# Optimization experiments

Hardware: AMD Instinct MI355X
Metric: run time of the kernel (lower is better)

The kernel has to match this reference:

```python
import math
import jax, jax.numpy as jnp
from jax import lax

D_MODEL = 1024
BATCH = 16
SEQ = 256
DEPTH = 4
DEC_BATCH = 4
DEC_SEQ = 1024
PAST_LEN = 512

GRID_W = 64
N_MIXERS = 2
N_HYENA_LAYERS = (DEPTH + N_MIXERS - 1) // N_MIXERS
N_ATTN_LAYERS = DEPTH // N_MIXERS
HEAD_DIM = 128
N_HEADS = D_MODEL // HEAD_DIM
N_KV_HEADS = 2
GROUP = N_HEADS // N_KV_HEADS
QKV_DIM = (N_HEADS + 2 * N_KV_HEADS) * HEAD_DIM
Q_BLOCK = 128
ROPE_THETA = 10000.0
D_FF = ((8 * D_MODEL + 3 * 256 - 1) // (3 * 256)) * 256
N_BANDS = 16
FILTER_EMB = 1 + 2 * N_BANDS
FILTER_HIDDEN = 64
DECAY_TARGET = 1e-2
FAST_DECAY_PCT = 0.3
SLOW_DECAY_PCT = 1.5
MIN_DECAY = math.log(DECAY_TARGET) / SLOW_DECAY_PCT
MAX_DECAY = math.log(DECAY_TARGET) / FAST_DECAY_PCT
EPS = 1e-6


def rmsnorm(x, g):
    x32 = x.astype(jnp.float32)
    y = x32 * lax.rsqrt(jnp.mean(x32 * x32, axis=-1, keepdims=True) + EPS)
    return (y * g.astype(jnp.float32)).astype(x.dtype)


def adaln(cond, w, b):
    m = jax.nn.silu(cond) @ w + b
    return jnp.split(m[..., None, :], 6, axis=-1)


def modulate(x, g, shift, scale):
    return rmsnorm(x, g) * (1.0 + scale) + shift


def short_conv3(z, w, b):
    zp = jnp.pad(z, ((0, 0), (1, 1), (0, 0)))
    return zp[:, :-2] * w[0] + zp[:, 1:-1] * w[1] + zp[:, 2:] * w[2] + b


def hyena_filters(L, w1, b1, freq, w2, b2, w3):
    f32 = jnp.float32
    t = jnp.arange(L, dtype=f32) / L
    bands = jnp.arange(1, N_BANDS + 1, dtype=f32)
    ang = 2.0 * math.pi * t[:, None] * bands[None, :]
    feats = jnp.concatenate([t[:, None], jnp.cos(ang), jnp.sin(ang)], axis=-1)
    freq = freq.astype(f32)
    h = jnp.sin(freq[0] * (feats @ w1.astype(f32) + b1.astype(f32)))
    h = jnp.sin(freq[1] * (h @ w2.astype(f32) + b2.astype(f32)))
    h = h @ w3.astype(f32)
    deltas = jnp.abs(jnp.linspace(MIN_DECAY, MAX_DECAY, D_MODEL, dtype=f32))
    window = jnp.exp(-t[:, None] * deltas[None, :])
    h_f = h[:, :D_MODEL] * window
    h_b = h[:, D_MODEL:] * window * (jnp.arange(L) > 0).astype(f32)[:, None]
    norm = jnp.sqrt(jnp.sum(h_f * h_f + h_b * h_b, axis=0, keepdims=True) + EPS)
    return h_f / norm, h_b / norm


def bidir_long_conv(u, h_f, h_b, bias):
    L = u.shape[1]
    n = 2 * L
    u32 = u.astype(jnp.float32)
    Hf = jnp.fft.rfft(h_f, n=n, axis=0)
    Hb = jnp.fft.rfft(h_b, n=n, axis=0)
    y_f = jnp.fft.irfft(jnp.fft.rfft(u32, n=n, axis=1) * Hf, n=n, axis=1)[:, :L]
    y_b = jnp.flip(jnp.fft.irfft(jnp.fft.rfft(jnp.flip(u32, axis=1), n=n, axis=1) * Hb, n=n, axis=1)[:, :L], axis=1)
    return (y_f + y_b + u32 * bias.astype(jnp.float32)).astype(u.dtype)


def hyena_mixer(h, w_in, conv_w, conv_b, f_w1, f_b1, f_freq, f_w2, f_b2, f_w3, bias, w_out):
    L = h.shape[1]
    z = short_conv3(h @ w_in, conv_w, conv_b)
    x0, x1, v = jnp.split(z, 3, axis=-1)
    h_f, h_b = hyena_filters(L, f_w1, f_b1, f_freq, f_w2, f_b2, f_w3)
    y = x0 * bidir_long_conv(x1 * v, h_f, h_b, bias)
    return y @ w_out


def qkv_heads(h, w_qkv, q_g, k_g):
    B, T, _ = h.shape
    qkv = h @ w_qkv
    q = qkv[..., :N_HEADS * HEAD_DIM].reshape(B, T, N_HEADS, HEAD_DIM)
    k = qkv[..., N_HEADS * HEAD_DIM:(N_HEADS + N_KV_HEADS) * HEAD_DIM].reshape(B, T, N_KV_HEADS, HEAD_DIM)
    v = qkv[..., (N_HEADS + N_KV_HEADS) * HEAD_DIM:].reshape(B, T, N_KV_HEADS, HEAD_DIM)
    return rmsnorm(q, q_g), rmsnorm(k, k_g), v


def axial_rope_tables(T):
    ROWS = T // GRID_W
    row = jnp.repeat(jnp.arange(ROWS), GRID_W).astype(jnp.float32)
    col = jnp.tile(jnp.arange(GRID_W), ROWS).astype(jnp.float32)
    half = HEAD_DIM // 2
    freqs = ROPE_THETA ** (-jnp.arange(0, half, 2, dtype=jnp.float32) / half)
    ang = jnp.concatenate([row[:, None] * freqs[None, :], col[:, None] * freqs[None, :]], axis=-1)
    return jnp.cos(ang), jnp.sin(ang)


def apply_rope(x, cos, sin):
    B, T, H, Dh = x.shape
    xr = x.astype(jnp.float32).reshape(B, T, H, Dh // 2, 2)
    a, b = xr[..., 0], xr[..., 1]
    c = cos[None, :, None, :]
    s = sin[None, :, None, :]
    out = jnp.stack([a * c - b * s, a * s + b * c], axis=-1)
    return out.reshape(B, T, H, Dh).astype(x.dtype)


def block_attention(q, k, v):
    B, Tq, _, _ = q.shape
    nblk = Tq // Q_BLOCK
    scale = HEAD_DIM ** -0.5
    qb = q.reshape(B, nblk, Q_BLOCK, N_KV_HEADS, GROUP, HEAD_DIM).swapaxes(0, 1)
    k32 = k.astype(jnp.float32)

    def one_block(qblk):
        s = jnp.einsum('bqkgd,bskd->bkgqs', qblk.astype(jnp.float32), k32) * scale
        p = jax.nn.softmax(s, axis=-1)
        return jnp.einsum('bkgqs,bskd->bqkgd', p.astype(v.dtype), v)

    o = lax.map(one_block, qb)
    return o.swapaxes(0, 1).reshape(B, Tq, N_HEADS * HEAD_DIM)


def swiglu(h, wg, wu, wd):
    return (jax.nn.silu(h @ wg) * (h @ wu)) @ wd


def setup_inputs(seed: int = 0) -> dict:
    key = jax.random.key(seed)
    ks = jax.random.split(key, 32)
    f32 = jnp.float32

    def nrm(k, shape, s):
        return jax.random.normal(k, shape, f32) * s

    D = D_MODEL
    NH, NA = N_HYENA_LAYERS, N_ATTN_LAYERS
    return {
        "x_prompt": nrm(ks[0], (BATCH, SEQ, D), 1.0),
        "x_sample": nrm(ks[1], (DEC_BATCH, DEC_SEQ, D), 1.0),
        "cache_k": nrm(ks[2], (DEC_BATCH, NA, PAST_LEN, N_KV_HEADS, HEAD_DIM), 1.0),
        "cache_v": nrm(ks[3], (DEC_BATCH, NA, PAST_LEN, N_KV_HEADS, HEAD_DIM), 1.0),
        "c": nrm(ks[4], (DEC_BATCH, D), 1.0),
        "c_ctx": nrm(ks[5], (D,), 1.0),
        "mod_w": nrm(ks[6], (DEPTH, D, 6 * D), 0.5 * D ** -0.5),
        "mod_b": nrm(ks[7], (DEPTH, 6 * D), 0.02),
        "norm_mix": 1.0 + nrm(ks[8], (DEPTH, D), 0.02),
        "norm_ffn": 1.0 + nrm(ks[9], (DEPTH, D), 0.02),
        "hy_w_in": nrm(ks[10], (NH, D, 3 * D), D ** -0.5),
        "hy_conv_w": nrm(ks[11], (NH, 3, 3 * D), 3 ** -0.5),
        "hy_conv_b": nrm(ks[12], (NH, 3 * D), 0.02),
        "hy_f_w1": nrm(ks[13], (NH, FILTER_EMB, FILTER_HIDDEN), FILTER_EMB ** -0.5),
        "hy_f_b1": nrm(ks[14], (NH, FILTER_HIDDEN), 0.02),
        "hy_f_freq": 1.0 + nrm(ks[15], (NH, 2, FILTER_HIDDEN), 0.02),
        "hy_f_w2": nrm(ks[16], (NH, FILTER_HIDDEN, FILTER_HIDDEN), FILTER_HIDDEN ** -0.5),
        "hy_f_b2": nrm(ks[17], (NH, FILTER_HIDDEN), 0.02),
        "hy_f_w3": nrm(ks[18], (NH, FILTER_HIDDEN, 2 * D), FILTER_HIDDEN ** -0.5),
        "hy_bias": nrm(ks[19], (NH, D), 0.1),
        "hy_w_out": nrm(ks[20], (NH, D, D), D ** -0.5),
        "at_w_qkv": nrm(ks[21], (NA, D, QKV_DIM), D ** -0.5),
        "at_q_norm": 1.0 + nrm(ks[22], (NA, HEAD_DIM), 0.02),
        "at_k_norm": 1.0 + nrm(ks[23], (NA, HEAD_DIM), 0.02),
        "at_w_out": nrm(ks[24], (NA, N_HEADS * HEAD_DIM, D), (N_HEADS * HEAD_DIM) ** -0.5),
        "ffn_w_gate": nrm(ks[25], (DEPTH, D, D_FF), D ** -0.5),
        "ffn_w_up": nrm(ks[26], (DEPTH, D, D_FF), D ** -0.5),
        "ffn_w_down": nrm(ks[27], (DEPTH, D_FF, D), D_FF ** -0.5),
        "final_norm": 1.0 + nrm(ks[28], (D,), 0.02),
    }


def reference(x_prompt, x_sample, cache_k, cache_v, c, c_ctx,
              mod_w, mod_b, norm_mix, norm_ffn,
              hy_w_in, hy_conv_w, hy_conv_b, hy_f_w1, hy_f_b1, hy_f_freq, hy_f_w2, hy_f_b2, hy_f_w3,
              hy_bias, hy_w_out,
              at_w_qkv, at_q_norm, at_k_norm, at_w_out,
              ffn_w_gate, ffn_w_up, ffn_w_down, final_norm):
    y_p = x_prompt
    y_s = x_sample
    cos_s, sin_s = axial_rope_tables(y_s.shape[1])
    new_k_list, new_v_list = [], []

    for i in range(DEPTH):
        sh_p, sc_p, g_p, sh2_p, sc2_p, g2_p = adaln(c_ctx, mod_w[i], mod_b[i])
        sh_s, sc_s, g_s, sh2_s, sc2_s, g2_s = adaln(c, mod_w[i], mod_b[i])
        h_p = modulate(y_p, norm_mix[i], sh_p, sc_p)
        h_s = modulate(y_s, norm_mix[i], sh_s, sc_s)
        j = i // N_MIXERS
        if i % N_MIXERS == 0:
            hy = (hy_w_in[j], hy_conv_w[j], hy_conv_b[j], hy_f_w1[j], hy_f_b1[j], hy_f_freq[j],
                  hy_f_w2[j], hy_f_b2[j], hy_f_w3[j], hy_bias[j], hy_w_out[j])
            m_p = hyena_mixer(h_p, *hy)
            m_s = hyena_mixer(h_s, *hy)
        else:
            q_p, k_p, v_p = qkv_heads(h_p, at_w_qkv[j], at_q_norm[j], at_k_norm[j])
            new_k_list.append(k_p)
            new_v_list.append(v_p)
            m_p = block_attention(q_p, k_p, v_p) @ at_w_out[j]
            q_s, k_s, v_s = qkv_heads(h_s, at_w_qkv[j], at_q_norm[j], at_k_norm[j])
            q_s = apply_rope(q_s, cos_s, sin_s)
            k_s = apply_rope(k_s, cos_s, sin_s)
            k_all = jnp.concatenate([k_s, cache_k[:, j]], axis=1)
            v_all = jnp.concatenate([v_s, cache_v[:, j]], axis=1)
            m_s = block_attention(q_s, k_all, v_all) @ at_w_out[j]
        y_p = y_p + g_p * m_p
        y_s = y_s + g_s * m_s
        f_p = modulate(y_p, norm_ffn[i], sh2_p, sc2_p)
        f_s = modulate(y_s, norm_ffn[i], sh2_s, sc2_s)
        y_p = y_p + g2_p * swiglu(f_p, ffn_w_gate[i], ffn_w_up[i], ffn_w_down[i])
        y_s = y_s + g2_s * swiglu(f_s, ffn_w_gate[i], ffn_w_up[i], ffn_w_down[i])

    y_prompt = rmsnorm(y_p, final_norm)
    y_sample = rmsnorm(y_s, final_norm)
    new_k = jnp.stack(new_k_list, axis=1)
    new_v = jnp.stack(new_v_list, axis=1)
    return (y_prompt, y_sample, new_k, new_v)
```

## Files before the change

kernel.hip:

```cpp
#include <hip/hip_runtime.h>
#include <hip/hip_cooperative_groups.h>
#include <cstdio>
#include <cstdint>
namespace cg = cooperative_groups;

typedef unsigned short bf16_t;
typedef short bf16x8 __attribute__((ext_vector_type(8)));
typedef float f32x4 __attribute__((ext_vector_type(4)));
typedef unsigned u32x4 __attribute__((ext_vector_type(4)));
typedef float f32x16 __attribute__((ext_vector_type(16)));

constexpr int D = 1024, MTOK = 8192, NPR = 4096;
constexpr int DFF = 2816, QKVD = 1536;
constexpr float EPS = 1e-6f;
constexpr float MIN_DECAY = -3.0701134573253944f, MAX_DECAY = -15.350567286626972f;

constexpr size_t MiB = 1u << 20;
constexpr size_t WS_MOD = 1 * MiB, WS_MODP = 2 * MiB, WS_FSQP = 6 * MiB, WS_RNORM = 7 * MiB, WS_FILT = 8 * MiB;
constexpr size_t WS_WIN = 28 * MiB, WS_WHO = 40 * MiB, WS_WQKV = 44 * MiB, WS_WAO = 50 * MiB, WS_WGU = 54 * MiB, WS_WDN = 98 * MiB;
constexpr size_t WS_Y = 120 * MiB, WS_XN = 152 * MiB, WS_R = 168 * MiB;
constexpr size_t WS_ZT = WS_R, WS_YG = WS_R + 48 * MiB, WS_P1 = WS_R + 64 * MiB;
constexpr size_t WS_QKV = WS_R, WS_Q = WS_R + 24 * MiB, WS_KP = WS_R + 40 * MiB, WS_VP = WS_R + 42 * MiB, WS_O = WS_R + 44 * MiB;
constexpr size_t WS_H = WS_R;
constexpr size_t WS_KS = WS_R + 96 * MiB, WS_VS = WS_R + 102 * MiB, WS_FRG = WS_R + 108 * MiB, WS_END = WS_R + 130 * MiB;
// ... 35 lines not shown
struct TileDesc { const float* src; bf16_t* dst; int K, N, k0, n0, mode; };
constexpr int NT_WIN = 2 * 16 * 24, NT_WHO = 2 * 16 * 8, NT_WQKV = 2 * 16 * 12, NT_WAO = 2 * 16 * 8, NT_G = 4 * 16 * 22, NT_DN = 4 * 44 * 8;
constexpr int NT_CVT = NT_WIN + NT_WHO + NT_WQKV + NT_WAO + 2 * NT_G + NT_DN;
__device__ __forceinline__ TileDesc cvt_decode(const Params& p, int t) {
  TileDesc d;
  if (t < NT_WIN) { const int l = t / (16 * 24), r = t % (16 * 24); d.src = p.in[I_HWIN] + (size_t)l * D * 3072; d.dst = (bf16_t*)(p.ws + WS_WIN) + (size_t)l * 3072 * D; d.K = D; d.N = 3072; d.k0 = (r / 24) * 64; d.n0 = (r % 24) * 128; d.mode = 0; return d; }
  t -= NT_WIN;
  if (t < NT_WHO) { const int l = t / 128, r = t % 128; d.src = p.in[I_HWOUT] + (size_t)l * D * D; d.dst = (bf16_t*)(p.ws + WS_WHO) + (size_t)l * D * D; d.K = D; d.N = D; d.k0 = (r / 8) * 64; d.n0 = (r % 8) * 128; d.mode = 0; return d; }
  t -= NT_WHO;
  if (t < NT_WQKV) { const int l = t / (16 * 12), r = t % (16 * 12); d.src = p.in[I_WQKV] + (size_t)l * D * QKVD; d.dst = (bf16_t*)(p.ws + WS_WQKV) + (size_t)l * QKVD * D; d.K = D; d.N = QKVD; d.k0 = (r / 12) * 64; d.n0 = (r % 12) * 128; d.mode = 0; return d; }
  t -= NT_WQKV;
  if (t < NT_WAO) { const int l = t / 128, r = t % 128; d.src = p.in[I_WAO] + (size_t)l * D * D; d.dst = (bf16_t*)(p.ws + WS_WAO) + (size_t)l * D * D; d.K = D; d.N = D; d.k0 = (r / 8) * 64; d.n0 = (r % 8) * 128; d.mode = 0; return d; }
  t -= NT_WAO;
  if (t < 2 * NT_G) { const int up = t >= NT_G ? 1 : 0; t -= up * NT_G; const int l = t / (16 * 22), r = t % (16 * 22);
    d.src = p.in[up ? I_WU : I_WG] + (size_t)l * D * DFF; d.dst = (bf16_t*)(p.ws + WS_WGU) + (size_t)l * 2 * DFF * D; d.K = D; d.N = DFF; d.k0 = (r / 22) * 64; d.n0 = (r % 22) * 128; d.mode = 1 + up; return d; }
  t -= 2 * NT_G;
  { const int l = t / (44 * 8), r = t % (44 * 8); d.src = p.in[I_WD] + (size_t)l * DFF * D; d.dst = (bf16_t*)(p.ws + WS_WDN) + (size_t)l * D * DFF; d.K = DFF; d.N = D; d.k0 = (r / 8) * 64; d.n0 = (r % 8) * 128; d.mode = 0; return d; }
}
__device__ __forceinline__ void cvt_load(const TileDesc& d, int tid, f32x4 (&v)[4]) {
  const int r = tid >> 5, c4 = (tid & 31) * 4;
#pragma unroll
  for (int h = 0; h < 4; ++h) v[h] = *(const f32x4*)(d.src + (size_t)(d.k0 + r + 16 * h) * d.N + d.n0 + c4);
}
__device__ void cvt_all(const Params& p, float* tile  ) {
  const int tid = tidx(), G = gridDim.x;
  int t = blockIdx.x;
  if (t >= NT_CVT) return;
  TileDesc cur = cvt_decode(p, t);
  f32x4 v[4];
  cvt_load(cur, tid, v);
  for (;;) {
    __syncthreads();
    {
      const int r = tid >> 5, c4 = (tid & 31) * 4;
#pragma unroll
      for (int h = 0; h < 4; ++h) { float* q = tile + (r + 16 * h) * 129 + c4; q[0] = v[h][0]; q[1] = v[h][1]; q[2] = v[h][2]; q[3] = v[h][3]; }
    }
    const int tn = t + G; const bool has = tn < NT_CVT;
    TileDesc nx = cur;
    if (has) { nx = cvt_decode(p, tn); cvt_load(nx, tid, v); }
    __syncthreads();
    {
      const int n = tid >> 2, kc = (tid & 3) * 16;
      u32x4 w0, w1;
      w0.x = pack2(tile[(kc + 0) * 129 + n], tile[(kc + 1) * 129 + n]); w0.y = pack2(tile[(kc + 2) * 129 + n], tile[(kc + 3) * 129 + n]);
      w0.z = pack2(tile[(kc + 4) * 129 + n], tile[(kc + 5) * 129 + n]); w0.w = pack2(tile[(kc + 6) * 129 + n], tile[(kc + 7) * 129 + n]);
      w1.x = pack2(tile[(kc + 8) * 129 + n], tile[(kc + 9) * 129 + n]); w1.y = pack2(tile[(kc + 10) * 129 + n], tile[(kc + 11) * 129 + n]);
      w1.z = pack2(tile[(kc + 12) * 129 + n], tile[(kc + 13) * 129 + n]); w1.w = pack2(tile[(kc + 14) * 129 + n], tile[(kc + 15) * 129 + n]);
      const int ng = cur.n0 + n;
      const int row = cur.mode == 0 ? ng : ((ng >> 7) * 256 + (ng & 127) + (cur.mode == 2 ? 128 : 0));
      bf16_t* o = cur.dst + (size_t)row * cur.K + cur.k0 + kc;
      *(u32x4*)o = w0; *(u32x4*)(o + 8) = w1;
    }
    if (!has) break;
    cur = nx; t = tn;
  }
  __syncthreads();
}

constexpr int NT_MOD = 4 * 3 * 16;
__device__ void task_mod(const Params& p, int t, float* sl  ) {
  const int tid = tidx();
  const int l = t / 48, rem = t % 48, cb = rem / 16, kc = rem % 16;
  __syncthreads();
  if (tid < 320) {
    const int j = tid >> 6, k = kc * 64 + (tid & 63);
    const float x = j < 4 ? p.in[I_C][j * D + k] : p.in[I_CCTX][k];
    sl[tid] = silu_f(x);
  }
  __syncthreads();
  const int n = cb * 2048 + tid * 4;
  const float* w = p.in[I_MODW] + ((size_t)l * D + kc * 64) * 6144 + n;
  f32x4 a0 = {0.f, 0.f, 0.f, 0.f}, a1 = a0, a2 = a0, a3 = a0, a4 = a0;
#pragma unroll 8
  for (int k = 0; k < 64; ++k) {
    const f32x4 wv = *(const f32x4*)(w + (size_t)k * 6144);
    a0 += wv * sl[k]; a1 += wv * sl[64 + k]; a2 += wv * sl[128 + k]; a3 += wv * sl[192 + k]; a4 += wv * sl[256 + k];
  }
  float* o = (float*)(p.ws + WS_ZT) + ((size_t)(kc * 4 + l) * 5) * 6144 + n;
  *(f32x4*)o = a0; *(f32x4*)(o + 6144) = a1; *(f32x4*)(o + 2 * 6144) = a2; *(f32x4*)(o + 3 * 6144) = a3; *(f32x4*)(o + 4 * 6144) = a4;
}

constexpr int NT_FILT = 320;
__device__ void task_filt(const Params& p, int t, float* h1  , float* h2  ) {
  const int tid = tidx(), lane = tid & 63, wid = __builtin_amdgcn_readfirstlane(tid >> 6);
  const int combo = t >> 3, nchunk = t & 7;
  const int j = combo / 20, r = combo % 20;
  const int lsel = r < 4 ? 0 : 1, tchunk = r < 4 ? r : r - 4, L = lsel ? 1024 : 256;
  const int tt = lane, tpos = tchunk * 64 + tt;
  const float tn = (float)tpos / (float)L;
  const float* __restrict__ w1 = p.in[I_FW1] + (size_t)j * 33 * 64;
  const float* __restrict__ b1 = p.in[I_FB1] + j * 64;
  const float* __restrict__ fr = p.in[I_FFREQ] + j * 128;
  const float* __restrict__ w2 = p.in[I_FW2] + (size_t)j * 64 * 64;
  const float* __restrict__ b2 = p.in[I_FB2] + j * 64;
  const float* __restrict__ w3 = p.in[I_FW3] + (size_t)j * 64 * 2048;
  __syncthreads();
  {
    const int u0 = wid * 8;
    float acc[8];
#pragma unroll
    for (int uu = 0; uu < 8; ++uu) acc[uu] = tn * w1[u0 + uu];
    for (int b = 1; b <= 16; ++b) {
      const float rev = tn * (float)b;
      const float cs = cos_rev(rev), sn = sin_rev(rev);
#pragma unroll
      for (int uu = 0; uu < 8; ++uu) acc[uu] += cs * w1[b * 64 + u0 + uu] + sn * w1[(16 + b) * 64 + u0 + uu];
    }
#pragma unroll
    for (int uu = 0; uu < 8; ++uu) h1[tt * 65 + u0 + uu] = sin_rev(INV_2PI * (fr[u0 + uu] * (acc[uu] + b1[u0 + uu])));
  }
  __syncthreads();
  {
    const int u0 = wid * 8;
    float acc[8];
#pragma unroll
    for (int uu = 0; uu < 8; ++uu) acc[uu] = 0.f;
    for (int v = 0; v < 64; ++v) {
      const float hv = h1[tt * 65 + v];
#pragma unroll
      for (int uu = 0; uu < 8; ++uu) acc[uu] += hv * w2[v * 64 + u0 + uu];
    }
#pragma unroll
    for (int uu = 0; uu < 8; ++uu) h2[tt * 65 + u0 + uu] = sin_rev(INV_2PI * (fr[64 + u0 + uu] * (acc[uu] + b2[u0 + uu])));
  }
  __syncthreads();
  float* fsq = (float*)(p.ws + WS_FSQP) + ((size_t)((j * 2 + lsel) * 16 + tchunk)) * 2048;
  const int nb = nchunk * 256 + wid * 32;
  float acc[32];
#pragma unroll
  for (int q = 0; q < 32; ++q) acc[q] = 0.f;
  for (int v = 0; v < 64; ++v) {
    const float hv = h2[tt * 65 + v];
    const float* __restrict__ wr = w3 + v * 2048 + nb;
#pragma unroll
    for (int q = 0; q < 32; ++q) acc[q] += hv * wr[q];
  }
#pragma unroll
  for (int q = 0; q < 32; ++q) {
    const int n = nb + q, c = n & 1023; const bool isb = n >= 1024;
    const float delta = fabsf(MIN_DECAY + (MAX_DECAY - MIN_DECAY) * ((float)c / 1023.f));
    float val = acc[q] * expf(-tn * delta);
    if (isb && tpos == 0) val = 0.f;
    bf16_t* rec = (bf16_t*)(p.ws + WS_FRG) + (size_t)j * FRG_J + (lsel ? FRG_L1 : 0) + (size_t)c * (4 * L + 40);
    if (isb && tpos == 0) rec[0] = 0;
    else { const int i = isb ? (L + tpos) : (L - tpos); const bf16_t bv = f2bf(val); rec[i] = bv; rec[2 * L + 40 + i - 1] = bv; }
    const float s = wave_sum(val * val);
    if (lane == 0) fsq[n] = s;
  }
}

__device__ void phase_p0(const Params& p, unsigned char* lds) {
  float* fl = (float*)lds;
  const int G = gridDim.x, b = blockIdx.x, tid = tidx();
  for (int t = b; t < NT_FILT + NT_MOD; t += G) {
    __syncthreads();
    if (t < NT_FILT) task_filt(p, t, fl, fl + 64 * 65);
    else task_mod(p, t - NT_FILT, fl);
  }
  cvt_all(p, fl);
  {
    f32x4* Y = (f32x4*)(p.ws + WS_Y);
    const f32x4* xp = (const f32x4*)p.in[I_XP]; const f32x4* xs = (const f32x4*)p.in[I_XS];
    const int half = NPR * D / 4;
    for (int i = b * 512 + tid; i < 2 * half; i += G * 512) Y[i] = i < half ? xp[i] : xs[i - half];
  }
  {
    bf16_t* KS = (bf16_t*)(p.ws + WS_KS); bf16_t* VS = (bf16_t*)(p.ws + WS_VS);
    const int n = 4 * 2 * 512 * 256;
    for (int i = b * 512 + tid; i < n; i += G * 512) {
      const int e = i & 255, pos = (i >> 8) & 511, j = (i >> 17) & 1, bb = i >> 18;
      const size_t o = ((size_t)(j * 4 + bb) * 1536 + 1024 + pos) * 256 + e;
      KS[o] = f2bf(p.in[I_CK][i]); VS[o] = f2bf(p.in[I_CV][i]);
    }
  }
}

__device__ void phase_p0b(const Params& p) {
  const int G = gridDim.x, b = blockIdx.x, tid = tidx();
  float* MOD = (float*)(p.ws + WS_MOD); const float* MP = (const float*)(p.ws + WS_ZT);
  for (int i = b * 512 + tid; i < 4 * 5 * 6144; i += G * 512) {
    const int n = i % 6144, l = i / (5 * 6144);
    float s = p.in[I_MODB][l * 6144 + n];
#pragma unroll
    for (int kc = 0; kc < 16; ++kc) s += MP[(size_t)kc * (4 * 5 * 6144) + i];
    MOD[i] = s;
  }
  float* RN = (float*)(p.ws + WS_RNORM); const float* FS = (const float*)(p.ws + WS_FSQP);
  for (int i = b * 512 + tid; i < 4096; i += G * 512) {
    const int c = i & 1023, jl = i >> 10, nch = (jl & 1) ? 16 : 4;
    float s = 0.f;
    for (int ch = 0; ch < nch; ++ch) s += FS[((size_t)jl * 16 + ch) * 2048 + c] + FS[((size_t)jl * 16 + ch) * 2048 + 1024 + c];
    RN[i] = 1.f / sqrtf(s + EPS);
  }
}

__device__ void phase_nm(const Params& p, int layer, int which, bool addp) {
  const int lane = tidx() & 63, wid = tidx() >> 6;
  float* Y = (float*)(p.ws + WS_Y); const float* P1 = (const float*)(p.ws + WS_P1); bf16_t* XN = (bf16_t*)(p.ws + WS_XN);
  const float* g = p.in[which ? I_NFFN : I_NMIX] + layer * D;
  for (int m = blockIdx.x * 8 + wid; m < MTOK; m += gridDim.x * 8) {
    float* y = Y + (size_t)m * D;
    f32x4 v[4]; float ss = 0.f;
#pragma unroll
    for (int i = 0; i < 4; ++i) { v[i] = *(const f32x4*)(y + i * 256 + lane * 4);
      if (addp) { v[i] += *(const f32x4*)(P1 + (size_t)m * D + i * 256 + lane * 4); *(f32x4*)(y + i * 256 + lane * 4) = v[i]; }
      ss += v[i][0] * v[i][0] + v[i][1] * v[i][1] + v[i][2] * v[i][2] + v[i][3] * v[i][3]; }
    ss = wave_sum(ss);
    const float r = rsqrtf(ss * (1.f / D) + EPS);
    const float* mod = (const float*)(p.ws + WS_MOD) + (size_t)(layer * 5 + cond_of(m)) * 6144 + which * 3072;
#pragma unroll
    for (int i = 0; i < 4; ++i) {
      const int k = i * 256 + lane * 4;
      const f32x4 gg = *(const f32x4*)(g + k), sh = *(const f32x4*)(mod + k), sc = *(const f32x4*)(mod + 1024 + k);
      float o[4];
#pragma unroll
      for (int e = 0; e < 4; ++e) o[e] = (v[i][e] * r * gg[e]) * (1.f + sc[e]) + sh[e];
      uint2 w; w.x = pack2(o[0], o[1]); w.y = pack2(o[2], o[3]);
      *(uint2*)(XN + (size_t)m * D + k) = w;
    }
  }
}

__device__ void phase_final(const Params& p) {
  const int lane = tidx() & 63, wid = tidx() >> 6;
  const float* Y = (const float*)(p.ws + WS_Y);
  const float* g = p.in[I_FN];
  for (int m = blockIdx.x * 8 + wid; m < MTOK; m += gridDim.x * 8) {
    const float* y = Y + (size_t)m * D;
    f32x4 v[4]; float ss = 0.f;
#pragma unroll
    for (int i = 0; i < 4; ++i) { v[i] = *(const f32x4*)(y + i * 256 + lane * 4) + *(const f32x4*)((const float*)(p.ws + WS_P1) + (size_t)m * D + i * 256 + lane * 4);
      ss += v[i][0] * v[i][0] + v[i][1] * v[i][1] + v[i][2] * v[i][2] + v[i][3] * v[i][3]; }
    ss = wave_sum(ss);
    const float r = rsqrtf(ss * (1.f / D) + EPS);
#pragma unroll
    for (int i = 0; i < 4; ++i) {
      const int k = i * 256 + lane * 4;
      const f32x4 gg = *(const f32x4*)(g + k);
      f32x4 o; o[0] = v[i][0] * r * gg[0]; o[1] = v[i][1] * r * gg[1]; o[2] = v[i][2] * r * gg[2]; o[3] = v[i][3] * r * gg[3];
// ... 183 lines not shown
#pragma unroll
                    for (int n = 0; n < 2; ++n) acc[a][b][m][n] = (f32x4){0.f, 0.f, 0.f, 0.f};
        cur = nxt; cA = nA; cB = nB; ++ui;
        if constexpr (ALIGN_EPI) { if (wr == 1) PG8_BAR; }
    }
    PG8_WAIT_V(0);
    if constexpr (!ALIGN_EPI) { if (wr == 0) PG8_BAR; }
    PG8_BAR;
    if constexpr (Epi::AFTER_DRAIN) { E.fused(acc, cur, wr, wc, fr, fq, lds, wid, lane); S.done(cur); }
#undef PG8_SA
#undef PG8_SB
#undef PG8_STAGE
#undef PG8_LDA
#undef PG8_LDB
#undef PG8_MMA
#undef PG8_WAIT_V
#undef PG8_WAIT_L
#undef PG8_BAR
#undef PG8_SCHED
}
}

template <class Epi>
__device__ __forceinline__ void gemm_run(unsigned char* lds, const bf16_t* A, const bf16_t* Bt, int M, int N, int Ktot, int KS, const Epi& E) {
    pg8::StaticOrder S; S.init(M, N, KS, (int)gridDim.x, (int)blockIdx.x);
    pg8::Gemm g; g.A = A; g.Bt = Bt; g.M = M; g.N = N; g.K = Ktot / KS; g.ld = Ktot;
    __syncthreads();
    pg8::gemm_phase<Epi, pg8::StaticOrder, true, true>((PG8_LAS unsigned char*)lds, g, S, E);
    __syncthreads();
}


#define LDSP __attribute__((address_space(3)))
constexpr int LC_FR = 0, LC_U = 66176, LC_X0 = LC_U + 20480, LC_S = LC_X0 + 20480, LC_Z = LC_S + 17408;
__device__ void phase_lc(const Params& p, int j, unsigned char* lds_) {
  LDSP unsigned char* lds = (LDSP unsigned char*)lds_;
  const int tid = tidx(), lane = tid & 63, wid = tid >> 6, n = lane & 31, hi = lane >> 5;
  const bf16_t* ZT = (const bf16_t*)(p.ws + WS_ZT); bf16_t* YG = (bf16_t*)(p.ws + WS_YG);
  const float* cw = p.in[I_HCW] + (size_t)j * 3 * 3072; const float* cb = p.in[I_HCB] + (size_t)j * 3072;
  for (int q = blockIdx.x; q < 1024; q += gridDim.x) {
    const int lsel = q < 512 ? 1 : 0, qq = q & 511, cg = qq >> 2, tb = (lsel ? 4 : 0) + (qq & 3);
    const int L = lsel ? 1024 : 256, P = L >> 5, REC = 4 * L + 40, c0 = cg * 8;
    const size_t m0 = (size_t)tb * 1024;
    __syncthreads();
    {
      const u32x4* src = (const u32x4*)((const bf16_t*)(p.ws + WS_FRG) + (size_t)j * FRG_J + (lsel ? FRG_L1 : 0) + (size_t)c0 * REC);
      LDSP u32x4* dst = (LDSP u32x4*)(lds + LC_FR);
      for (int i = tid; i < REC; i += 512) dst[i] = src[i];
    }
    for (int task = tid; task < 1024; task += 512) {
      const int ch = task >> 7, tok0 = (task & 127) * 8;
      const bool first = (tok0 & (L - 1)) == 0, last = ((tok0 + 8) & (L - 1)) == 0;
      float sc[3][8];
#pragma unroll
      for (int part = 0; part < 3; ++part) {
        const int chn = part * 1024 + c0 + ch;
        const bf16_t* z = ZT + (size_t)chn * MTOK + m0 + tok0;
        const u32x4 w = *(const u32x4*)z;
        float zv[10];
        zv[0] = first ? 0.f : bf2f(z[-1]); zv[9] = last ? 0.f : bf2f(z[8]);
        zv[1] = __uint_as_float(w.x << 16); zv[2] = __uint_as_float(w.x & 0xFFFF0000u); zv[3] = __uint_as_float(w.y << 16); zv[4] = __uint_as_float(w.y & 0xFFFF0000u);
        zv[5] = __uint_as_float(w.z << 16); zv[6] = __uint_as_float(w.z & 0xFFFF0000u); zv[7] = __uint_as_float(w.w << 16); zv[8] = __uint_as_float(w.w & 0xFFFF0000u);
        const float w0 = cw[chn], w1 = cw[3072 + chn], w2 = cw[2 * 3072 + chn], bb = cb[chn];
#pragma unroll
        for (int i = 0; i < 8; ++i) sc[part][i] = zv[i] * w0 + zv[i + 1] * w1 + zv[i + 2] * w2 + bb;
      }
      u32x4 xo, uo;
      xo.x = pack2(sc[0][0], sc[0][1]); xo.y = pack2(sc[0][2], sc[0][3]); xo.z = pack2(sc[0][4], sc[0][5]); xo.w = pack2(sc[0][6], sc[0][7]);
      uo.x = pack2(sc[1][0] * sc[2][0], sc[1][1] * sc[2][1]); uo.y = pack2(sc[1][2] * sc[2][2], sc[1][3] * sc[2][3]);
      uo.z = pack2(sc[1][4] * sc[2][4], sc[1][5] * sc[2][5]); uo.w = pack2(sc[1][6] * sc[2][6], sc[1][7] * sc[2][7]);
      const int po = (ch * 1280 + tok0 + 8 * (tok0 >> 5)) * 2;
      *(LDSP u32x4*)(lds + LC_U + po) = uo; *(LDSP u32x4*)(lds + LC_X0 + po) = xo;
    }
    if (tid < 4) ((LDSP unsigned*)(lds + LC_Z))[tid] = 0u;
    __syncthreads();
    f32x16 acc;
#pragma unroll
    for (int r = 0; r < 16; ++r) acc[r] = 0.f;
    {
      const int par = n & 1;
      LDSP const unsigned char* fa = lds + LC_FR + wid * (REC * 2) + (par ? (2 * L + 40) * 2 : 0) + 2 * (L - n - par + 8 * hi);
      LDSP const unsigned char* ub = lds + LC_U + wid * 2560 + (40 * n + 8 * hi) * 2;
      const int ti = n & (P - 1);
      for (int dl = -(P - 1); dl <= P - 1; ++dl) {
        const bool valid = (unsigned)(ti - dl) < (unsigned)P;
#pragma unroll
        for (int ks = 0; ks < 2; ++ks) {
          LDSP const volatile unsigned* ap = (LDSP const volatile unsigned*)(fa + 2 * (-32 * dl + 16 * ks));
          u32x4 aw; aw.x = ap[0]; aw.y = ap[1]; aw.z = ap[2]; aw.w = ap[3];
          LDSP const unsigned char* bp = valid ? (ub + (-40 * dl + 16 * ks) * 2) : (lds + LC_Z);
          const bf16x8 bfrag = *(LDSP const bf16x8*)bp;
          acc = __builtin_amdgcn_mfma_f32_32x32x16_bf16(__builtin_bit_cast(bf16x8, aw), bfrag, acc, 0, 0, 0);
        }
      }
    }
    {
      const float rn = ((const float*)(p.ws + WS_RNORM))[(j * 2 + lsel) * 1024 + c0 + wid], bs = p.in[I_HBIAS][j * D + c0 + wid];
      LDSP const bf16_t* uu = (LDSP const bf16_t*)(lds + LC_U) + wid * 1280 + 40 * n;
      LDSP const bf16_t* xx = (LDSP const bf16_t*)(lds + LC_X0) + wid * 1280 + 40 * n;
      LDSP bf16_t* so = (LDSP bf16_t*)(lds + LC_S) + wid * 1088 + 34 * n;
#pragma unroll
      for (int r = 0; r < 16; ++r) {
        const int row = (r & 3) + 8 * (r >> 2) + 4 * hi;
        const float y = acc[r] * rn + bf2f(uu[row]) * bs;
        so[row] = f2bf(bf2f(xx[row]) * y);
      }
    }
    __syncthreads();
    for (int tok = tid; tok < 1024; tok += 512) {
      LDSP const bf16_t* so = (LDSP const bf16_t*)(lds + LC_S) + tok + 2 * (tok >> 5);
      u32x4 w;
      w.x = (unsigned)so[0] | ((unsigned)so[1088] << 16); w.y = (unsigned)so[2 * 1088] | ((unsigned)so[3 * 1088] << 16);
      w.z = (unsigned)so[4 * 1088] | ((unsigned)so[5 * 1088] << 16); w.w = (unsigned)so[6 * 1088] | ((unsigned)so[7 * 1088] << 16);
      *(u32x4*)(YG + (m0 + tok) * D + c0) = w;
    }
  }
  __syncthreads();
}

__device__ void phase_qkvpost(const Params& p, int j) {
  const int lane = tidx() & 63, wid = tidx() >> 6;
  const unsigned* QKV = (const unsigned*)(p.ws + WS_QKV);
  unsigned* Q = (unsigned*)(p.ws + WS_Q); unsigned* KP = (unsigned*)(p.ws + WS_KP); unsigned* VP = (unsigned*)(p.ws + WS_VP);
  unsigned* KS = (unsigned*)(p.ws + WS_KS) + (size_t)j * 4 * 1536 * 128; unsigned* VS = (unsigned*)(p.ws + WS_VS) + (size_t)j * 4 * 1536 * 128;
  const float* qn = p.in[I_QN] + j * 128; const float* kn = p.in[I_KN] + j * 128;
  float* newk = p.out + (size_t)2 * NPR * D; float* newv = newk + (size_t)16 * 2 * 256 * 256;
  const float qg0 = qn[2 * lane], qg1 = qn[2 * lane + 1], kg0 = kn[2 * lane], kg1 = kn[2 * lane + 1];
  const float freq = exp2f(-(float)(lane & 31) * 0.41524101186092029f);
  for (int m = blockIdx.x * 8 + wid; m < MTOK; m += gridDim.x * 8) {
    const bool smp = m >= NPR;
    float cs = 1.f, sn = 0.f;
    if (smp) { const int t = (m - NPR) & 1023; const float pos = (float)(lane < 32 ? (t >> 6) : (t & 63)); const float rev = (pos * freq) * INV_2PI; cs = cos_rev(rev); sn = sin_rev(rev); }
    for (int s = 0; s < 12; ++s) {
      const unsigned raw = QKV[(size_t)m * 768 + s * 64 + lane];
      float x0 = __uint_as_float(raw << 16), x1 = __uint_as_float(raw & 0xFFFF0000u);
      if (s < 10) {
        const float ss = wave_sum(x0 * x0 + x1 * x1);
        const float r = rsqrtf(ss * (1.f / 128.f) + EPS);
        x0 = x0 * r * (s < 8 ? qg0 : kg0); x1 = x1 * r * (s < 8 ? qg1 : kg1);
        if (smp) { const float a = x0, b = x1; x0 = a * cs - b * sn; x1 = a * sn + b * cs; }
      }
      const unsigned w = pack2(x0, x1);
      if (s < 8) Q[(size_t)m * 512 + s * 64 + lane] = w;
      else {
        const int kv = (s - 8) & 1; const bool isk = s < 10;
        if (!smp) {
          (isk ? KP : VP)[(size_t)m * 128 + kv * 64 + lane] = w;
          const int b = m >> 8, t = m & 255;
          float* o = (isk ? newk : newv) + ((((size_t)b * 2 + j) * 256 + t) * 2 + kv) * 128 + 2 * lane;
          o[0] = x0; o[1] = x1;
        } else {
          const int b = (m - NPR) >> 10, t = (m - NPR) & 1023;
          (isk ? KS : VS)[((size_t)b * 1536 + t) * 128 + kv * 64 + lane] = w;
        }
      }
    }
  }
}


namespace att {
typedef unsigned short bf16;
constexpr int   D = 128, NW = 8, QBLK = 32, KVBLK = 64;
constexpr float SCALE = 0.088388347648318440f;
constexpr float THR = 8.f;
constexpr int SDEPTH = 2;
constexpr int LDQ = 1024, LDK = 256, LDO = 1024;
constexpr size_t SHM_V = KVBLK * D * 2, SHM_K = KVBLK * D * 2, SHM_ATTN = 2 * SHM_V + 2 * SHM_K + NW * 64 * 4;

using s16x4  = __attribute__((ext_vector_type(4))) short;
using f32x16 = __attribute__((ext_vector_type(16))) float;
using f32x8  = __attribute__((ext_vector_type(8))) float;

#define KSWZ(row, colB) ((row) * 256 + ((colB) ^ (((row) & 7) << 4)))
#define SBAR() __builtin_amdgcn_sched_barrier(0)
__device__ __forceinline__ int crow(int r, int hi) { return (r & 3) + 8 * (r >> 2) + 4 * hi; }
__device__ __forceinline__ unsigned cvtpk(float lo, float hi) {
  unsigned r; asm volatile("v_cvt_pk_bf16_f32 %0, %1, %2" : "=v"(r) : "v"(lo), "v"(hi)); return r;
}
template <typename TIn> struct Stage;
template <> struct Stage<bf16>  { using T = bf16x8;
  __device__ static __forceinline__ T ld8(const bf16* p) { return *reinterpret_cast<const bf16x8*>(p); }
  __device__ static __forceinline__ bf16x8 tobf(T x) { return x; } };
template <> struct Stage<float> { using T = f32x8;
  __device__ static __forceinline__ T ld8(const float* p) { return *reinterpret_cast<const f32x8*>(p); }
  __device__ static __forceinline__ bf16x8 tobf(T x) {
    u32x4 w = {cvtpk(x[0], x[1]), cvtpk(x[2], x[3]), cvtpk(x[4], x[5]), cvtpk(x[6], x[7])}; return *reinterpret_cast<bf16x8*>(&w); } };

__device__ __forceinline__ void partialSM(f32x16& p0, f32x16& p1, float& m_reg, float& mn, float& alpha) {
  constexpr float C = SCALE * 1.4426950408889634f;
  float pmax = p0[0]; for (int r = 1; r < 16; ++r) pmax = fmaxf(pmax, p0[r]); for (int r = 0; r < 16; ++r) pmax = fmaxf(pmax, p1[r]);
  { auto rr = __builtin_amdgcn_permlane32_swap(__float_as_uint(pmax), __float_as_uint(pmax), false, false);
    pmax = fmaxf(__uint_as_float(rr[0]), __uint_as_float(rr[1])); }
  if (__builtin_expect(__all(pmax - m_reg <= THR / SCALE), 1)) { mn = m_reg; alpha = 1.f; }
  else { mn = fmaxf(m_reg, pmax); alpha = __builtin_amdgcn_exp2f((m_reg - mn) * C); m_reg = mn; }
  float mnC = -mn * C;
  for (int r = 0; r < 16; ++r) p0[r] = fmaf(p0[r], C, mnC); for (int r = 0; r < 16; ++r) p1[r] = fmaf(p1[r], C, mnC);
  for (int r = 0; r < 16; ++r) p0[r] = __builtin_amdgcn_exp2f(p0[r]);
}
__device__ __forceinline__ void finishSM(f32x16& p0, f32x16& p1, float alpha, float& l_reg, bf16x8& pa0, bf16x8& pa1, bf16x8& pa2, bf16x8& pa3) {
  for (int r = 0; r < 16; ++r) p1[r] = __builtin_amdgcn_exp2f(p1[r]);
  float ps = 0; for (int r = 0; r < 16; ++r) ps += p0[r]; for (int r = 0; r < 16; ++r) ps += p1[r];
  { auto rr = __builtin_amdgcn_permlane32_swap(__float_as_uint(ps), __float_as_uint(ps), false, false);
    ps = __uint_as_float(rr[0]) + __uint_as_float(rr[1]); }
  l_reg = l_reg * alpha + ps;
#define PK4(P, BASE, OUT) do { unsigned a0 = cvtpk(P[BASE + 0], P[BASE + 1]), a1 = cvtpk(P[BASE + 2], P[BASE + 3]);   \
    unsigned b0 = cvtpk(P[BASE + 4], P[BASE + 5]), b1 = cvtpk(P[BASE + 6], P[BASE + 7]);                              \
    auto r0 = __builtin_amdgcn_permlane32_swap(a0, b0, false, false); auto r1 = __builtin_amdgcn_permlane32_swap(a1, b1, false, false); \
    u32x4 w = {r0[0], r1[0], r0[1], r1[1]}; OUT = *reinterpret_cast<bf16x8*>(&w); } while (0)
  PK4(p0, 0, pa0); PK4(p0, 8, pa1); PK4(p1, 0, pa2); PK4(p1, 8, pa3);
#undef PK4
}
__device__ __forceinline__ void qkt(f32x16& p0, f32x16& p1, const bf16* Ks, const bf16x8* qr, int r32, int hi) {
  p0 = f32x16{}; p1 = f32x16{};
  for (int d0 = 0; d0 < 8; ++d0) { int cb = (d0 * 16 + hi * 8) * 2;
// ... 239 lines not shown
```

Baseline: 1.708 ms.

## Stage filter MLP weights in LDS, software-pipeline conv MFMA loop, unroll loops

```diff
diff --git a/kernel.hip b/kernel.hip
--- a/kernel.hip
+++ b/kernel.hip
@@ -141,25 +141,32 @@
 }
 
 constexpr int NT_FILT = 320;
-__device__ void task_filt(const Params& p, int t, float* h1  , float* h2  ) {
+constexpr int FL_H1 = 0, FL_H2 = 4160, FL_W1 = 8320, FL_W2 = FL_W1 + 2112, FL_W3 = FL_W2 + 4096, FL_END = FL_W3 + 16384;
+__device__ void task_filt(const Params& p, int t, float* fl) {
   const int tid = tidx(), lane = tid & 63, wid = __builtin_amdgcn_readfirstlane(tid >> 6);
   const int combo = t >> 3, nchunk = t & 7;
   const int j = combo / 20, r = combo % 20;
   const int lsel = r < 4 ? 0 : 1, tchunk = r < 4 ? r : r - 4, L = lsel ? 1024 : 256;
   const int tt = lane, tpos = tchunk * 64 + tt;
   const float tn = (float)tpos / (float)L;
-  const float* __restrict__ w1 = p.in[I_FW1] + (size_t)j * 33 * 64;
-  const float* __restrict__ b1 = p.in[I_FB1] + j * 64;
-  const float* __restrict__ fr = p.in[I_FFREQ] + j * 128;
-  const float* __restrict__ w2 = p.in[I_FW2] + (size_t)j * 64 * 64;
-  const float* __restrict__ b2 = p.in[I_FB2] + j * 64;
-  const float* __restrict__ w3 = p.in[I_FW3] + (size_t)j * 64 * 2048;
+  float* h1 = fl + FL_H1; float* h2 = fl + FL_H2; float* w1 = fl + FL_W1; float* w2 = fl + FL_W2; float* w3 = fl + FL_W3;
+  const float* b1 = p.in[I_FB1] + j * 64; const float* fr = p.in[I_FFREQ] + j * 128; const float* b2 = p.in[I_FB2] + j * 64;
   __syncthreads();
   {
-    const int u0 = wid * 8;
+    const f32x4* g1 = (const f32x4*)(p.in[I_FW1] + (size_t)j * 33 * 64); const f32x4* g2 = (const f32x4*)(p.in[I_FW2] + (size_t)j * 64 * 64);
+    const float* g3 = p.in[I_FW3] + (size_t)j * 64 * 2048 + nchunk * 256;
+    for (int i = tid; i < 528; i += 512) ((f32x4*)w1)[i] = g1[i];
+    for (int i = tid; i < 1024; i += 512) ((f32x4*)w2)[i] = g2[i];
+#pragma unroll
+    for (int h = 0; h < 8; ++h) { const int i = tid + 512 * h, v = i >> 6, c4 = (i & 63) * 4; *(f32x4*)(w3 + v * 256 + c4) = *(const f32x4*)(g3 + (size_t)v * 2048 + c4); }
+  }
+  __syncthreads();
+  const int u0 = wid * 8;
+  {
     float acc[8];
 #pragma unroll
     for (int uu = 0; uu < 8; ++uu) acc[uu] = tn * w1[u0 + uu];
+#pragma unroll 4
     for (int b = 1; b <= 16; ++b) {
       const float rev = tn * (float)b;
       const float cs = cos_rev(rev), sn = sin_rev(rev);
@@ -171,10 +178,10 @@
   }
   __syncthreads();
   {
-    const int u0 = wid * 8;
     float acc[8];
 #pragma unroll
     for (int uu = 0; uu < 8; ++uu) acc[uu] = 0.f;
+#pragma unroll 8
     for (int v = 0; v < 64; ++v) {
       const float hv = h1[tt * 65 + v];
 #pragma unroll
@@ -189,9 +196,10 @@
   float acc[32];
 #pragma unroll
   for (int q = 0; q < 32; ++q) acc[q] = 0.f;
+#pragma unroll 4
   for (int v = 0; v < 64; ++v) {
     const float hv = h2[tt * 65 + v];
-    const float* __restrict__ wr = w3 + v * 2048 + nb;
+    const float* wr = w3 + v * 256 + wid * 32;
 #pragma unroll
     for (int q = 0; q < 32; ++q) acc[q] += hv * wr[q];
   }
@@ -199,14 +207,18 @@
   for (int q = 0; q < 32; ++q) {
     const int n = nb + q, c = n & 1023; const bool isb = n >= 1024;
     const float delta = fabsf(MIN_DECAY + (MAX_DECAY - MIN_DECAY) * ((float)c / 1023.f));
-    float val = acc[q] * expf(-tn * delta);
+    float val = acc[q] * __expf(-tn * delta);
     if (isb && tpos == 0) val = 0.f;
     bf16_t* rec = (bf16_t*)(p.ws + WS_FRG) + (size_t)j * FRG_J + (lsel ? FRG_L1 : 0) + (size_t)c * (4 * L + 40);
     if (isb && tpos == 0) rec[0] = 0;
     else { const int i = isb ? (L + tpos) : (L - tpos); const bf16_t bv = f2bf(val); rec[i] = bv; rec[2 * L + 40 + i - 1] = bv; }
-    const float s = wave_sum(val * val);
-    if (lane == 0) fsq[n] = s;
-  }
+    acc[q] = val * val;
+  }
+  __syncthreads();
+#pragma unroll
+  for (int q = 0; q < 32; ++q) h1[(wid * 32 + q) * 65 + lane] = acc[q];
+  __syncthreads();
+  if (tid < 256) { float s = 0.f; for (int k = 0; k < 64; ++k) s += h1[tid * 65 + ((k + tid) & 63)]; fsq[nchunk * 256 + tid] = s; }
 }
 
 __device__ void phase_p0(const Params& p, unsigned char* lds) {
@@ -214,7 +226,7 @@
   const int G = gridDim.x, b = blockIdx.x, tid = tidx();
   for (int t = b; t < NT_FILT + NT_MOD; t += G) {
     __syncthreads();
-    if (t < NT_FILT) task_filt(p, t, fl, fl + 64 * 65);
+    if (t < NT_FILT) task_filt(p, t, fl);
     else task_mod(p, t - NT_FILT, fl);
   }
   cvt_all(p, fl);
@@ -564,17 +576,21 @@
       LDSP const unsigned char* fa = lds + LC_FR + wid * (REC * 2) + (par ? (2 * L + 40) * 2 : 0) + 2 * (L - n - par + 8 * hi);
       LDSP const unsigned char* ub = lds + LC_U + wid * 2560 + (40 * n + 8 * hi) * 2;
       const int ti = n & (P - 1);
-      for (int dl = -(P - 1); dl <= P - 1; ++dl) {
-        const bool valid = (unsigned)(ti - dl) < (unsigned)P;
-#pragma unroll
-        for (int ks = 0; ks < 2; ++ks) {
-          LDSP const volatile unsigned* ap = (LDSP const volatile unsigned*)(fa + 2 * (-32 * dl + 16 * ks));
-          u32x4 aw; aw.x = ap[0]; aw.y = ap[1]; aw.z = ap[2]; aw.w = ap[3];
-          LDSP const unsigned char* bp = valid ? (ub + (-40 * dl + 16 * ks) * 2) : (lds + LC_Z);
-          const bf16x8 bfrag = *(LDSP const bf16x8*)bp;
-          acc = __builtin_amdgcn_mfma_f32_32x32x16_bf16(__builtin_bit_cast(bf16x8, aw), bfrag, acc, 0, 0, 0);
-        }
+#define LC_LOAD(s_, AW, BF) do { const int dl_ = ((s_) >> 1) - (P - 1), ks_ = (s_) & 1; \
+        LDSP const volatile unsigned* ap_ = (LDSP const volatile unsigned*)(fa + 2 * (-32 * dl_ + 16 * ks_)); \
+        AW.x = ap_[0]; AW.y = ap_[1]; AW.z = ap_[2]; AW.w = ap_[3]; \
+        LDSP const unsigned char* bp_ = ((unsigned)(ti - dl_) < (unsigned)P) ? (ub + (-40 * dl_ + 16 * ks_) * 2) : (lds + LC_Z); \
+        BF = *(LDSP const volatile bf16x8*)bp_; } while (0)
+      const int nsteps = 2 * (2 * P - 1);
+      u32x4 a0, a1; bf16x8 b0, b1;
+      LC_LOAD(0, a0, b0);
+      for (int s2 = 0; s2 < nsteps; s2 += 2) {
+        LC_LOAD(s2 + 1, a1, b1);
+        acc = __builtin_amdgcn_mfma_f32_32x32x16_bf16(__builtin_bit_cast(bf16x8, a0), b0, acc, 0, 0, 0);
+        if (s2 + 2 < nsteps) LC_LOAD(s2 + 2, a0, b0);
+        acc = __builtin_amdgcn_mfma_f32_32x32x16_bf16(__builtin_bit_cast(bf16x8, a1), b1, acc, 0, 0, 0);
       }
+#undef LC_LOAD
     }
     {
       const float rn = ((const float*)(p.ws + WS_RNORM))[(j * 2 + lsel) * 1024 + c0 + wid], bs = p.in[I_HBIAS][j * D + c0 + wid];
@@ -613,6 +629,7 @@
     const bool smp = m >= NPR;
     float cs = 1.f, sn = 0.f;
     if (smp) { const int t = (m - NPR) & 1023; const float pos = (float)(lane < 32 ? (t >> 6) : (t & 63)); const float rev = (pos * freq) * INV_2PI; cs = cos_rev(rev); sn = sin_rev(rev); }
+#pragma unroll
     for (int s = 0; s < 12; ++s) {
       const unsigned raw = QKV[(size_t)m * 768 + s * 64 + lane];
       float x0 = __uint_as_float(raw << 16), x1 = __uint_as_float(raw & 0xFFFF0000u);
```

Result: faster. 1.668 ms (-2.3%).
